# Kernel tuning notes

Hardware: AMD Instinct MI355X
Metric: run time of the kernel (lower is better)

The kernel has to match this reference:

```python
"""Hybrid decoder layer: parallel RWKV-7 time mixing and DSA-style indexer-selected sparse attention, merged by per-channel sigmoid gates (Griffin-style), followed by a dense SwiGLU FFN.

Inputs: x (BATCH, SEQ, D_MODEL) float32 plus all learned parameters.
Output: (BATCH, SEQ, D_MODEL) after one layer and the final RMSNorm.
"""
import jax, jax.numpy as jnp
from jax import lax
import numpy as np

D_MODEL = 1024
BATCH = 4
SEQ = 8192
DEPTH = 1

HEAD_DIM = 64
RWKV_HEADS = 8
RWKV_WIDTH = RWKV_HEADS * HEAD_DIM
ATT_HEADS = 8
ATT_WIDTH = ATT_HEADS * HEAD_DIM
IDX_HEADS = 8
IDX_DIM = 64
DECAY_RANK = 64
AAA_RANK = 64
GATE_RANK = 128
MAX_TOPK = 256
Q_BLOCK = 128
ROPE_THETA = 10000.0
D_FF = ((8 * D_MODEL // 3 + 255) // 256) * 256
NORM_EPS = 1e-6
LNX_EPS = 64e-5

RWKV_COLS = 3 * RWKV_WIDTH + DECAY_RANK + AAA_RANK + GATE_RANK
ATT_COLS = 3 * ATT_WIDTH
IDX_COLS = IDX_HEADS * IDX_DIM + IDX_DIM + IDX_HEADS
GATE_COLS = 2 * D_MODEL
IN_COLS = RWKV_COLS + ATT_COLS + IDX_COLS + GATE_COLS


def rmsnorm(x, g):
    xf = x.astype(jnp.float32)
    y = xf * lax.rsqrt(jnp.mean(xf * xf, axis=-1, keepdims=True) + NORM_EPS)
    return (y * g.astype(jnp.float32)).astype(x.dtype)


def rope(t):
    S, D = t.shape[1], t.shape[-1]
    half = D // 2
    inv = 1.0 / (ROPE_THETA ** (jnp.arange(half, dtype=jnp.float32) * 2.0 / D))
    ang = jnp.arange(S, dtype=jnp.float32)[:, None] * inv[None, :]
    cos = jnp.cos(ang)[None, :, None, :]
    sin = jnp.sin(ang)[None, :, None, :]
    tf = t.astype(jnp.float32)
    t1, t2 = tf[..., :half], tf[..., half:]
    return jnp.concatenate([t1 * cos - t2 * sin, t1 * sin + t2 * cos], axis=-1).astype(t.dtype)


def token_shift(p, mu):
    prev = jnp.pad(p, ((0, 0), (1, 0), (0, 0)))[:, :-1]
    return p + (prev - p) * mu


def rwkv7_mix(p, w_decay_up, w0, a_up, a0, g_up, k_k, k_a, r_k, lnx_g, lnx_b):
    B, S, _ = p.shape
    H, N = RWKV_HEADS, HEAD_DIM
    c = np.cumsum([RWKV_WIDTH, RWKV_WIDTH, RWKV_WIDTH, DECAY_RANK, AAA_RANK])
    r, k, v, wd, ad, gd = jnp.split(p, c, axis=-1)
    w = -jax.nn.softplus(-(w0 + jnp.tanh(wd) @ w_decay_up)) - 0.5
    a = jax.nn.sigmoid(a0 + ad @ a_up)
    g = jax.nn.sigmoid(gd) @ g_up
    kk = (k * k_k).reshape(B, S, H, N).astype(jnp.float32)
    kk = kk / jnp.maximum(jnp.linalg.norm(kk, axis=-1, keepdims=True), 1e-12)
    k = k * (1.0 + (a - 1.0) * k_a)
    heads = lambda t: t.reshape(B, S, H, N).astype(jnp.float32)
    r_h, k_h, v_h, a_h = heads(r), heads(k), heads(v), heads(a)
    decay = jnp.exp(-jnp.exp(heads(w)))
    tm = lambda t: jnp.moveaxis(t, 1, 0)

    def step(state, inp):
        r_t, d_t, k_t, v_t, kk_t, a_t = inp
        sa = jnp.einsum('bhij,bhj->bhi', state, -kk_t)
        state = (state * d_t[:, :, None, :]
                 + sa[..., None] * (kk_t * a_t)[:, :, None, :]
                 + v_t[..., None] * k_t[:, :, None, :])
        y_t = jnp.einsum('bhij,bhj->bhi', state, r_t)
        return state, y_t

    state0 = jnp.zeros((B, H, N, N), jnp.float32)
    _, y = lax.scan(step, state0, (tm(r_h), tm(decay), tm(k_h), tm(v_h), tm(kk), tm(a_h)))
    y = jnp.moveaxis(y, 0, 1)
    mean = jnp.mean(y, axis=-1, keepdims=True)
    var = jnp.mean(jnp.square(y - mean), axis=-1, keepdims=True)
    y = (y - mean) * lax.rsqrt(var + LNX_EPS)
    y = y * lnx_g.reshape(H, N) + lnx_b.reshape(H, N)
    bonus = jnp.sum(r_h * k_h * r_k.astype(jnp.float32), axis=-1, keepdims=True) * v_h
    y = (y + bonus).reshape(B, S, RWKV_WIDTH).astype(p.dtype)
    return y * g


def dsa_attention(q, k, v, q_idx, k_idx, w_idx):
    B, S, H, Dh = q.shape
    topk = min(MAX_TOPK, S // 4)
    nb = S // Q_BLOCK
    blk = lambda t: jnp.moveaxis(t.reshape((B, nb, Q_BLOCK) + t.shape[2:]), 1, 0)
    key_pos = jnp.arange(S)
    idx_scale = IDX_DIM ** -0.5 * IDX_HEADS ** -0.5

    def one_block(args):
        qb, qib, wib, bi = args
        t = bi * Q_BLOCK + jnp.arange(Q_BLOCK)
        sc = jax.nn.relu(jnp.einsum('bqhd,bsd->bqhs', qib, k_idx).astype(jnp.float32))
        score = jnp.einsum('bqhs,bqh->bqs', sc, wib.astype(jnp.float32)) * idx_scale
        causal = key_pos[None, None, :] <= t[None, :, None]
        score = jnp.where(causal, score, -jnp.inf)
        _, sel = lax.top_k(score, topk)
        valid = sel <= t[None, :, None]
        kg = jax.vmap(lambda kb, ib: kb[ib])(k, sel)
        vg = jax.vmap(lambda vb, ib: vb[ib])(v, sel)
        logits = jnp.einsum('bqhd,bqkhd->bqhk', qb, kg).astype(jnp.float32) * Dh ** -0.5
        logits = jnp.where(valid[:, :, None, :], logits, -jnp.inf)
        prob = jax.nn.softmax(logits, axis=-1).astype(vg.dtype)
        return jnp.einsum('bqhk,bqkhd->bqhd', prob, vg)

    out = lax.map(one_block, (blk(q), blk(q_idx), blk(w_idx), jnp.arange(nb)))
    return jnp.moveaxis(out, 0, 1).reshape(B, S, H * Dh)


def setup_inputs(seed: int = 0) -> dict:
    key = jax.random.key(seed)
    ks = jax.random.split(key, 24)
    nrm = lambda k, shape, s: jax.random.normal(k, shape, jnp.float32) * s
    return {
        "x": jax.random.normal(ks[0], (BATCH, SEQ, D_MODEL), jnp.float32),
        "norm1_g": 1.0 + nrm(ks[1], (D_MODEL,), 0.05),
        "w_in": nrm(ks[2], (D_MODEL, IN_COLS), D_MODEL ** -0.5),
        "tshift_mu": jax.random.uniform(ks[3], (RWKV_COLS,), jnp.float32),
        "w_decay_up": nrm(ks[4], (DECAY_RANK, RWKV_WIDTH), 0.5 * DECAY_RANK ** -0.5),
        "w0": nrm(ks[5], (RWKV_WIDTH,), 0.5),
        "a_up": nrm(ks[6], (AAA_RANK, RWKV_WIDTH), 0.5 * AAA_RANK ** -0.5),
        "a0": nrm(ks[7], (RWKV_WIDTH,), 0.5),
        "g_up": nrm(ks[8], (GATE_RANK, RWKV_WIDTH), GATE_RANK ** -0.5),
        "k_k": 0.85 + nrm(ks[9], (RWKV_WIDTH,), 0.05),
        "k_a": 1.0 + nrm(ks[10], (RWKV_WIDTH,), 0.05),
        "r_k": nrm(ks[11], (RWKV_HEADS, HEAD_DIM), 0.1),
        "lnx_g": 1.0 + nrm(ks[12], (RWKV_WIDTH,), 0.05),
        "lnx_b": nrm(ks[13], (RWKV_WIDTH,), 0.01),
        "w_o_rwkv": nrm(ks[14], (RWKV_WIDTH, D_MODEL), RWKV_WIDTH ** -0.5),
        "w_o_att": nrm(ks[15], (ATT_WIDTH, D_MODEL), ATT_WIDTH ** -0.5),
        "w_out": nrm(ks[16], (D_MODEL, D_MODEL), D_MODEL ** -0.5),
        "norm2_g": 1.0 + nrm(ks[17], (D_MODEL,), 0.05),
        "w_ffn_in": nrm(ks[18], (D_MODEL, 2 * D_FF), D_MODEL ** -0.5),
        "w_ffn_out": nrm(ks[19], (D_FF, D_MODEL), D_FF ** -0.5),
        "normf_g": 1.0 + nrm(ks[20], (D_MODEL,), 0.05),
    }


def reference(x, norm1_g, w_in, tshift_mu, w_decay_up, w0, a_up, a0, g_up, k_k, k_a, r_k,
              lnx_g, lnx_b, w_o_rwkv, w_o_att, w_out, norm2_g, w_ffn_in, w_ffn_out, normf_g):
    B, S, _ = x.shape
    h = x
    for _layer in range(DEPTH):
        u = rmsnorm(h, norm1_g)
        proj = u @ w_in
        c = np.cumsum([RWKV_COLS, ATT_COLS, IDX_COLS])
        p_rwkv, p_att, p_idx, p_gate = jnp.split(proj, c, axis=-1)

        y_a = rwkv7_mix(token_shift(p_rwkv, tshift_mu), w_decay_up, w0, a_up, a0, g_up,
                        k_k, k_a, r_k, lnx_g, lnx_b)

        q, k, v = jnp.split(p_att, 3, axis=-1)
        hv = lambda t: t.reshape(B, S, ATT_HEADS, HEAD_DIM)
        q, k, v = rope(hv(q)), rope(hv(k)), hv(v)
        ci = np.cumsum([IDX_HEADS * IDX_DIM, IDX_DIM])
        q_idx, k_idx, w_idx = jnp.split(p_idx, ci, axis=-1)
        q_idx = rope(q_idx.reshape(B, S, IDX_HEADS, IDX_DIM))
        k_idx = rope(k_idx[:, :, None, :])[:, :, 0, :]
        y_b = dsa_attention(q, k, v, q_idx, k_idx, w_idx)

        g_a, g_b = jnp.split(jax.nn.sigmoid(p_gate), 2, axis=-1)
        merged = g_a * (y_a @ w_o_rwkv) + g_b * (y_b @ w_o_att)
        h = h + merged @ w_out

        z = rmsnorm(h, norm2_g) @ w_ffn_in
        z_gate, z_up = jnp.split(z, 2, axis=-1)
        h = h + (jax.nn.silu(z_gate) * z_up) @ w_ffn_out
    return rmsnorm(h, normf_g)
```

## Files before the change

### kernel.hip

```cpp
#include <hip/hip_runtime.h>
#include <hip/hip_cooperative_groups.h>
#include <cstdio>
#include <cmath>
#include <cstring>
namespace cg = cooperative_groups;

typedef _Float16 half_t;
typedef _Float16 h8 __attribute__((ext_vector_type(8)));
typedef _Float16 h4 __attribute__((ext_vector_type(4)));
typedef _Float16 h2 __attribute__((ext_vector_type(2)));
typedef float f16v __attribute__((ext_vector_type(16)));
typedef float f4 __attribute__((ext_vector_type(4)));
typedef unsigned short u16;
typedef unsigned u32x4 __attribute__((ext_vector_type(4)));
typedef int i32x4 __attribute__((ext_vector_type(4)));

#define NTOK 32768
#define SEQ 8192
#define NTHREADS 512
#ifndef PROBE_DUP
#define PROBE_DUP -1
#endif
#ifndef LORA_PARTS
#define LORA_PARTS 7
// ... 91 lines not shown
    double sp = -1.0 / 1307674368000.0;
    sp = fma(sp, r2, 1.0 / 6227020800.0);
    sp = fma(sp, r2, -1.0 / 39916800.0);
    sp = fma(sp, r2, 1.0 / 362880.0);
    sp = fma(sp, r2, -1.0 / 5040.0);
    sp = fma(sp, r2, 1.0 / 120.0);
    sp = fma(sp, r2, -1.0 / 6.0);
    const double sn = fma(sp * r2, r, r);
    double cp = 1.0 / 20922789888000.0;
    cp = fma(cp, r2, -1.0 / 87178291200.0);
    cp = fma(cp, r2, 1.0 / 479001600.0);
    cp = fma(cp, r2, -1.0 / 3628800.0);
    cp = fma(cp, r2, 1.0 / 40320.0);
    cp = fma(cp, r2, -1.0 / 720.0);
    cp = fma(cp, r2, 1.0 / 24.0);
    cp = fma(cp, r2, -0.5);
    const double cs = fma(cp, r2, 1.0);
    const int q = ((int)n) & 3;
    double cc = (q & 1) ? sn : cs, ss = (q & 1) ? cs : sn;
    if (q == 1 || q == 2) cc = -cc;
    if (q == 2 || q == 3) ss = -ss;
    c = (float)cc; s = (float)ss;
}

__device__ __forceinline__ void rmsnorm_rows_f16(const float* __restrict__ x, const float* __restrict__ g, half_t* __restrict__ o) {
    const int lane = threadIdx.x & 63, wid = threadIdx.x >> 6;
    for (int row = blockIdx.x * 8 + wid; row < NTOK; row += gridDim.x * 8) {
        const f4* xr = (const f4*)(x + (size_t)row * 1024);
        f4 v[4]; float ss = 0.f;
#pragma unroll
        for (int i = 0; i < 4; ++i) { v[i] = xr[lane + 64 * i]; ss += v[i][0] * v[i][0] + v[i][1] * v[i][1] + v[i][2] * v[i][2] + v[i][3] * v[i][3]; }
        ss = wave_sum(ss);
        const float rs = rsqrtf(ss * (1.0f / 1024.0f) + 1e-6f);
#pragma unroll
        for (int i = 0; i < 4; ++i) {
            const f4 gg = ((const f4*)g)[lane + 64 * i];
            h4 w; w[0] = (half_t)(v[i][0] * rs * gg[0]); w[1] = (half_t)(v[i][1] * rs * gg[1]); w[2] = (half_t)(v[i][2] * rs * gg[2]); w[3] = (half_t)(v[i][3] * rs * gg[3]);
            *(h4*)(o + (size_t)row * 1024 + (lane + 64 * i) * 4) = w;
        }
    }
}

__device__ __forceinline__ void phase_convert(const Params& p, unsigned char* lds) {
    float* tile = (float*)lds;
    unsigned char* ws = p.ws;
    const int total = 1024 + 512 + 8 + 8 + 16 + 128 + 128 + 256 + 1408 + 704;
    for (int t = blockIdx.x; t < total; t += gridDim.x) {
        int j, r;
        if (t < 1024) { j = 0; r = t; } else if (t < 1536) { j = 1; r = t - 1024; } else if (t < 1544) { j = 2; r = t - 1536; } else if (t < 1552) { j = 3; r = t - 1544; }
        else if (t < 1568) { j = 4; r = t - 1552; } else if (t < 1696) { j = 5; r = t - 1568; } else if (t < 1824) { j = 6; r = t - 1696; } else if (t < 2080) { j = 7; r = t - 1824; }
        else if (t < 3488) { j = 8; r = t - 2080; } else { j = 9; r = t - 3488; }
        if (j == 0) conv_tile(p.in[I_WIN], 5960, 1024, 1, (half_t*)(ws + OFF_WIN), r / 64, r % 64, tile);
        else if (j == 1) conv_tile(p.in[I_WIN], 5960, 1024, 2, (half_t*)(ws + OFF_WG), r / 32, r % 32, tile);
        else if (j == 2) conv_tile(p.in[I_WDU], 512, 64, 0, (half_t*)(ws + OFF_WD), r / 8, r % 8, tile);
        else if (j == 3) conv_tile(p.in[I_AUP], 512, 64, 0, (half_t*)(ws + OFF_AUP), r / 8, r % 8, tile);
        else if (j == 4) conv_tile(p.in[I_GUP], 512, 128, 0, (half_t*)(ws + OFF_GUP), r / 8, r % 8, tile);
        else if (j == 5) conv_tile(p.in[I_WOR], 1024, 512, 0, (half_t*)(ws + OFF_WOR), r / 16, r % 16, tile);
        else if (j == 6) conv_tile(p.in[I_WOA], 1024, 512, 0, (half_t*)(ws + OFF_WOA), r / 16, r % 16, tile);
        else if (j == 7) conv_tile(p.in[I_WOUT], 1024, 1024, 0, (half_t*)(ws + OFF_WOUT), r / 16, r % 16, tile);
        else if (j == 8) conv_tile(p.in[I_WF1], 5632, 1024, 3, (half_t*)(ws + OFF_WF1), r / 88, r % 88, tile);
        else conv_tile(p.in[I_WF2], 1024, 2816, 0, (half_t*)(ws + OFF_WF2), r / 16, r % 16, tile);
    }
    float2* rope = (float2*)(ws + OFF_ROPE);
    for (int i = blockIdx.x * NTHREADS + threadIdx.x; i < SEQ * 32; i += gridDim.x * NTHREADS) {
        const int pos = i >> 5, j = i & 31;
        float c, s; sincos_d((double)pos * p.invf[j], c, s);
        rope[i] = make_float2(c, s);
    }
    rmsnorm_rows_f16(p.in[I_X], p.in[I_N1G], (half_t*)(ws + OFF_U16));
}

__device__ __forceinline__ u32x4 gload_asm(const void* p) {
    u32x4 r;
    asm volatile("global_load_dwordx4 %0, %1, off" : "=&v"(r) : "v"(p) : "memory");
    return r;
}
__device__ __forceinline__ u32x4 gload_asm_s(const void* sbase, unsigned voff) {
    u32x4 r;
    asm volatile("global_load_dwordx4 %0, %1, %2" : "=&v"(r) : "v"(voff), "s"(sbase) : "memory");
    return r;
}
template <int NJ>
__device__ __forceinline__ void gemm_main(f16v (&acc)[2][NJ], const half_t* __restrict__ A, int lda, const half_t* __restrict__ Bt, int ldb, int K, int m0, int n0, unsigned char* lds) {
    const int tid = threadIdx.x, lane = tid & 63, wid = tid >> 6, wm = wid >> 1, wn = wid & 1;
    constexpr int NB = NJ;
    constexpr int STAGE = 32768 + 64 * NJ * 128;
#pragma unroll
    for (int mi = 0; mi < 2; ++mi)
#pragma unroll
        for (int nj = 0; nj < NJ; ++nj)
#pragma unroll
            for (int e = 0; e < 16; ++e) acc[mi][nj][e] = 0.f;
    const int srow = tid >> 3, sch = tid & 7;
    const int swz_w = (sch ^ ((srow >> 1) & 7)) << 4;
    const half_t* Ag = A + (size_t)(m0 + srow) * lda + sch * 8;
    const half_t* Bg = Bt + (size_t)(n0 + srow) * ldb + sch * 8;
    u32x4 ra[4], rb[NB];
    const int nk = K >> 6;
#pragma unroll
    for (int i = 0; i < 4; ++i) ra[i] = *(const u32x4*)(Ag + (size_t)i * 64 * lda);
#pragma unroll
    for (int i = 0; i < NB; ++i) rb[i] = *(const u32x4*)(Bg + (size_t)i * 64 * ldb);
    __syncthreads();
#pragma unroll
    for (int i = 0; i < 4; ++i) *(u32x4*)(lds + (srow + 64 * i) * 128 + swz_w) = ra[i];
#pragma unroll
    for (int i = 0; i < NB; ++i) *(u32x4*)(lds + 32768 + (srow + 64 * i) * 128 + swz_w) = rb[i];
    {
        const int k0 = (nk > 1 ? 1 : 0) * 64;
#pragma unroll
        for (int i = 0; i < 4; ++i) ra[i] = *(const u32x4*)(Ag + (size_t)i * 64 * lda + k0);
#pragma unroll
        for (int i = 0; i < NB; ++i) rb[i] = *(const u32x4*)(Bg + (size_t)i * 64 * ldb + k0);
    }
    const int r31 = lane & 31, hh = lane >> 5;
    const int swz_r = (r31 >> 1) & 7;
    for (int kt = 0; kt < nk; ++kt) {
        __syncthreads();
        {
            unsigned char* nb = lds + ((kt + 1) & 1) * STAGE;
#pragma unroll
            for (int i = 0; i < 4; ++i) *(u32x4*)(nb + (srow + 64 * i) * 128 + swz_w) = ra[i];
#pragma unroll
            for (int i = 0; i < NB; ++i) *(u32x4*)(nb + 32768 + (srow + 64 * i) * 128 + swz_w) = rb[i];
            const int k0 = (kt + 2 < nk ? kt + 2 : nk - 1) * 64;
#pragma unroll
            for (int i = 0; i < 4; ++i) ra[i] = *(const u32x4*)(Ag + (size_t)i * 64 * lda + k0);
#pragma unroll
            for (int i = 0; i < NB; ++i) rb[i] = *(const u32x4*)(Bg + (size_t)i * 64 * ldb + k0);
            __builtin_amdgcn_sched_barrier(0);
        }
        const unsigned char* base = lds + (kt & 1) * STAGE;
        const unsigned char* aB = base + (wm * 64 + r31) * 128;
        const unsigned char* bB = base + 32768 + (wn * 32 * NJ + r31) * 128;
#pragma unroll
        for (int ks = 0; ks < 4; ++ks) {
            const int co = ((ks * 2 + hh) ^ swz_r) << 4;
            h8 af[2], bf[NJ];
#pragma unroll
            for (int mi = 0; mi < 2; ++mi) af[mi] = *(const h8*)(aB + mi * 32 * 128 + co);
#pragma unroll
            for (int nj = 0; nj < NJ; ++nj) bf[nj] = *(const h8*)(bB + nj * 32 * 128 + co);
#pragma unroll
            for (int mi = 0; mi < 2; ++mi)
#pragma unroll
                for (int nj = 0; nj < NJ; ++nj) acc[mi][nj] = __builtin_amdgcn_mfma_f32_32x32x16_f16(bf[nj], af[mi], acc[mi][nj], 0, 0, 0);
        }
    }
    asm volatile("s_waitcnt vmcnt(0)" ::: "memory");
}

#define XCD_TILE_LOOP(NTn) for (int L_ = (int)blockIdx.x >> 3; L_ < 16 * (NTn); L_ += (int)gridDim.x >> 3)
__device__ __forceinline__ void xcd_tile(int L, int NTn, int& mt, int& nt) {
    const int nfull = NTn >> 2, x16 = ((int)blockIdx.x & 7) * 16;
    if (L < nfull * 64) { const int q = L >> 6, r = L & 63; nt = q * 4 + ((r & 31) >> 3); mt = x16 + (r >> 5) * 8 + (r & 7); }
    else { const int r = L - nfull * 64; nt = nfull * 4 + (r >> 4); mt = x16 + (r & 15); }
}
__device__ __forceinline__ h4 pack4(float a, float b, float c, float d) { h4 w; w[0] = (half_t)a; w[1] = (half_t)b; w[2] = (half_t)c; w[3] = (half_t)d; return w; }

__device__ __forceinline__ void epi_inproj(const Params& p, f16v (&acc)[2][4], int m0, int n0) {
    const int tid = threadIdx.x, lane = tid & 63, wid = tid >> 6, wm = wid >> 1, wn = wid & 1, r31 = lane & 31, hh = lane >> 5;
    const int nb = n0 + wn * 128;
    if (nb >= 3968) return;
    unsigned char* ws = p.ws;
    const float2* rope = (const float2*)(ws + OFF_ROPE);
#pragma unroll
    for (int mi = 0; mi < 2; ++mi) {
        const int m = m0 + wm * 64 + mi * 32 + r31, pos = m & (SEQ - 1), b = m >> 13;
        if (nb < 1792) {
            half_t* dst = (half_t*)(ws + OFF_PR) + (size_t)m * 1792 + nb + hh * 4;
#pragma unroll
            for (int nj = 0; nj < 4; ++nj)
#pragma unroll
                for (int rg = 0; rg < 4; ++rg)
                    *(h4*)(dst + nj * 32 + rg * 8) = pack4(acc[mi][nj][rg * 4], acc[mi][nj][rg * 4 + 1], acc[mi][nj][rg * 4 + 2], acc[mi][nj][rg * 4 + 3]);
        } else {
#pragma unroll
            for (int hd = 0; hd < 2; ++hd) {
                const int nh = nb + hd * 64;
                half_t* dst; bool dorope = true; float sc = 1.0f;
                if (nh < 2304) { dst = (half_t*)(ws + OFF_Q) + (size_t)m * 512 + (nh - 1792); sc = 0.125f; }
                else if (nh < 2816) { dst = (half_t*)(ws + OFF_KH) + ((size_t)(b * 8 + ((nh - 2304) >> 6)) * SEQ + pos) * 64; }
                else if (nh < 3328) { dst = (half_t*)(ws + OFF_VH) + ((size_t)(b * 8 + ((nh - 2816) >> 6)) * SEQ + pos) * 64; dorope = false; }
                else if (nh < 3840) { dst = (half_t*)(ws + OFF_QI) + (size_t)m * 512 + (nh - 3328); }
                else if (nh == 3840) { dst = (half_t*)(ws + OFF_KI) + (size_t)m * 64; }
                else {
                    if (hd == 1) {
                        f4 w;
                        w[0] = acc[mi][2][0] * 0.044194173824159216f; w[1] = acc[mi][2][1] * 0.044194173824159216f;
                        w[2] = acc[mi][2][2] * 0.044194173824159216f; w[3] = acc[mi][2][3] * 0.044194173824159216f;
                        *(f4*)((float*)(ws + OFF_WI) + (size_t)m * 8 + hh * 4) = w;
                    }
                    continue;
                }
#pragma unroll
                for (int rg = 0; rg < 4; ++rg) {
                    const int d = rg * 8 + hh * 4;
                    float o1[4], o2[4];
                    if (dorope) {
                        const f4 cs0 = *(const f4*)(rope + pos * 32 + d), cs1 = *(const f4*)(rope + pos * 32 + d + 2);
                        const float c[4] = {cs0[0], cs0[2], cs1[0], cs1[2]}, s[4] = {cs0[1], cs0[3], cs1[1], cs1[3]};
#pragma unroll
                        for (int e = 0; e < 4; ++e) {
                            const float x1 = acc[mi][2 * hd][rg * 4 + e], x2 = acc[mi][2 * hd + 1][rg * 4 + e];
                            o1[e] = (x1 * c[e] - x2 * s[e]) * sc; o2[e] = (x1 * s[e] + x2 * c[e]) * sc;
                        }
                    } else {
#pragma unroll
                        for (int e = 0; e < 4; ++e) { o1[e] = acc[mi][2 * hd][rg * 4 + e]; o2[e] = acc[mi][2 * hd + 1][rg * 4 + e]; }
                    }
                    *(h4*)(dst + d) = pack4(o1[0], o1[1], o1[2], o1[3]);
                    *(h4*)(dst + d + 32) = pack4(o2[0], o2[1], o2[2], o2[3]);
                }
            }
        }
    }
}

__device__ __forceinline__ void phase_inproj(const Params& p, unsigned char* lds) {
    const half_t* A = (const half_t*)(p.ws + OFF_U16);
    const half_t* Bt = (const half_t*)(p.ws + OFF_WIN);
    XCD_TILE_LOOP(16) {
        int mt, nt; xcd_tile(L_, 16, mt, nt);
        f16v acc[2][4];
        gemm_main<4>(acc, A, 1024, Bt, 1024, 1024, mt * 256, nt * 256, lds);
        epi_inproj(p, acc, mt * 256, nt * 256);
    }
}

__device__ __forceinline__ void phase_prep(const Params& p) {
    const half_t* PR = (const half_t*)(p.ws + OFF_PR);
    half_t* LA = (half_t*)(p.ws + OFF_LA);
    const float* mu = p.in[I_MU];
    for (int i = blockIdx.x * NTHREADS + threadIdx.x; i < NTOK * 32; i += gridDim.x * NTHREADS) {
        const int m = i >> 5, c8 = (i & 31) * 8, pos = m & (SEQ - 1);
        const h8 cur = *(const h8*)(PR + (size_t)m * 1792 + 1536 + c8);
        h8 prv;
        if (pos > 0) prv = *(const h8*)(PR + (size_t)(m - 1) * 1792 + 1536 + c8);
        else {
#pragma unroll
            for (int e = 0; e < 8; ++e) prv[e] = (half_t)0.f;
        }
        h8 o;
#pragma unroll
        for (int e = 0; e < 8; ++e) {
            const float x = (float)cur[e], xp = (float)prv[e];
            const float s = x + (xp - x) * mu[1536 + c8 + e];
            float r;
            if (c8 < 64) r = tanhf(s); else if (c8 < 128) r = s; else r = sigm(s);
            o[e] = (half_t)r;
        }
        *(h8*)(LA + (size_t)m * 256 + c8) = o;
    }
}

__device__ __forceinline__ void ld_shift4(const half_t* cur, const half_t* prv, bool hasprev, const float* mu, float (&o)[4]) {
    const h4 a = *(const h4*)cur;
    h4 b;
    if (hasprev) b = *(const h4*)prv; else { b[0] = (half_t)0.f; b[1] = (half_t)0.f; b[2] = (half_t)0.f; b[3] = (half_t)0.f; }
    const f4 m4 = *(const f4*)mu;
#pragma unroll
    for (int e = 0; e < 4; ++e) { const float x = (float)a[e], xp = (float)b[e]; o[e] = x + (xp - x) * m4[e]; }
}

__device__ __forceinline__ void phase_lora(const Params& p, unsigned char* lds) {
    unsigned char* ws = p.ws;
    const half_t* LA = (const half_t*)(ws + OFF_LA);
    const half_t* PR = (const half_t*)(ws + OFF_PR);
    const int tid = threadIdx.x, lane = tid & 63, wid = tid >> 6, wm = wid >> 1, wn = wid & 1, r31 = lane & 31, hh = lane >> 5;
    if (LORA_PARTS & 1) for (int t = blockIdx.x; t < 128 * 2; t += gridDim.x) {
        const int mt = t >> 1, nt = t & 1, m0 = mt * 256, n0 = nt * 256, nb = n0 + wn * 128;
        f16v acc[2][4];
        gemm_main<4>(acc, LA, 256, (const half_t*)(ws + OFF_WD), 64, 64, m0, n0, lds);
        const float* w0 = p.in[I_W0];
#pragma unroll
        for (int mi = 0; mi < 2; ++mi) {
            const int m = m0 + wm * 64 + mi * 32 + r31, pos = m & (SEQ - 1), b = m >> 13;
#pragma unroll
            for (int nj = 0; nj < 4; ++nj)
#pragma unroll
                for (int rg = 0; rg < 4; ++rg) {
                    const int n = nb + nj * 32 + rg * 8 + hh * 4, h = n >> 6, j = n & 63;
                    const f4 w04 = *(const f4*)(w0 + n);
                    f4 dv;
#pragma unroll
                    for (int e = 0; e < 4; ++e) {
                        const float z = w04[e] + acc[mi][nj][rg * 4 + e];
                        dv[e] = __expf(-0.60653065971263342f / (1.0f + __expf(-z)));
                    }
                    *(f4*)((float*)(ws + OFF_D) + ((size_t)(b * 8 + h) * SEQ + pos) * 64 + j) = dv;
                }
        }
    }
    if (LORA_PARTS & 2) for (int t = blockIdx.x; t < 128 * 2; t += gridDim.x) {
        const int mt = t >> 1, nt = t & 1, m0 = mt * 256, n0 = nt * 256, nb = n0 + wn * 128;
        f16v acc[2][4];
        gemm_main<4>(acc, LA + 128, 256, (const half_t*)(ws + OFF_GUP), 128, 128, m0, n0, lds);
#pragma unroll
        for (int mi = 0; mi < 2; ++mi) {
            const int m = m0 + wm * 64 + mi * 32 + r31;
            half_t* G = (half_t*)(ws + OFF_G) + (size_t)m * 512 + nb + hh * 4;
#pragma unroll
            for (int nj = 0; nj < 4; ++nj)
#pragma unroll
                for (int rg = 0; rg < 4; ++rg)
                    *(h4*)(G + nj * 32 + rg * 8) = pack4(acc[mi][nj][rg * 4], acc[mi][nj][rg * 4 + 1], acc[mi][nj][rg * 4 + 2], acc[mi][nj][rg * 4 + 3]);
        }
    }
    if (LORA_PARTS & 4) for (int t = blockIdx.x; t < 128 * 4; t += gridDim.x) {
        const int mt = t >> 2, nt = t & 3, m0 = mt * 256, n0 = nt * 128;
        f16v acc[2][2];
        gemm_main<2>(acc, LA + 64, 256, (const half_t*)(ws + OFF_AUP), 64, 64, m0, n0, lds);
        const float* mu = p.in[I_MU]; const float* a0 = p.in[I_A0]; const float* kkw = p.in[I_KK]; const float* kaw = p.in[I_KA]; const float* rkw = p.in[I_RK];
        {
            const int h = (n0 >> 6) + wn;
#pragma unroll
            for (int mi = 0; mi < 2; ++mi) {
                const int m = m0 + wm * 64 + mi * 32 + r31, pos = m & (SEQ - 1), b = m >> 13;
                unsigned char* rec = (unsigned char*)p.out + ((size_t)(b * 8 + h) * SEQ + pos) * 512;
#pragma unroll
                for (int blk = 0; blk < 2; ++blk)
#pragma unroll
                    for (int rg = 0; rg < 4; ++rg) {
                        const int j = blk * 32 + rg * 8 + hh * 4, n = h * 64 + j;
                        const f4 a04 = *(const f4*)(a0 + n);
                        f4 av;
#pragma unroll
                        for (int e = 0; e < 4; ++e) av[e] = sigm(a04[e] + acc[mi][blk][rg * 4 + e]);
                        *(f4*)(rec + (j >> 2) * 32 + 16) = av;
                    }
            }
        }
        __threadfence_block();
        __syncthreads();
#pragma unroll 2
        for (int it = 0; it < 16; ++it) {
            const int idx = it * NTHREADS + tid, pair = idx >> 4, jg = idx & 15;
            const int m = m0 + (pair >> 1), h = (n0 >> 6) + (pair & 1), pos = m & (SEQ - 1), b = m >> 13, n = h * 64 + 4 * jg;
            const half_t* prow = PR + (size_t)m * 1792; const half_t* pprev = prow - 1792; const bool hp = pos > 0;
            float rs[4], ks[4], vs[4];
            ld_shift4(prow + n, pprev + n, hp, mu + n, rs);
            ld_shift4(prow + 512 + n, pprev + 512 + n, hp, mu + 512 + n, ks);
            ld_shift4(prow + 1024 + n, pprev + 1024 + n, hp, mu + 1024 + n, vs);
            unsigned char* rec = (unsigned char*)p.out + ((size_t)(b * 8 + h) * SEQ + pos) * 512 + jg * 32;
            const f4 av = *(const f4*)(rec + 16);
            const f4 kk4 = *(const f4*)(kkw + n), ka4 = *(const f4*)(kaw + n), rk4 = *(const f4*)(rkw + n);
            float kkr[4], kp[4], ss = 0.f, rka = 0.f;
#pragma unroll
            for (int e = 0; e < 4; ++e) {
                kkr[e] = ks[e] * kk4[e]; ss += kkr[e] * kkr[e];
                kp[e] = ks[e] * (1.0f + (av[e] - 1.0f) * ka4[e]);
                rka += rs[e] * kp[e] * rk4[e];
            }
            ss = rowsum16(ss); rka = rowsum16(rka);
            const float inv = 1.0f / fmaxf(sqrtf(ss), 1e-12f);
            h8 w0v, w1v;
#pragma unroll
            for (int e = 0; e < 4; ++e) {
                const float kk = kkr[e] * inv;
                w0v[e] = (half_t)rs[e]; w0v[4 + e] = (half_t)kp[e];
                w1v[e] = (half_t)kk; w1v[4 + e] = (half_t)(kk * av[e]);
            }
            *(h8*)rec = w0v;
            *(h8*)(rec + 16) = w1v;
            *(h4*)((half_t*)(ws + OFF_VS) + (size_t)m * 512 + n) = pack4(vs[0], vs[1], vs[2], vs[3]);
            if (jg == 0) ((float*)(ws + OFF_RK))[(size_t)m * 8 + h] = rka;
        }
    }
}

struct ScanIn { f4 d; u32x4 h0, h1; h2 v; };
__device__ __forceinline__ void phase_scan(const Params& p) {
    const int lane = threadIdx.x & 63, wid = threadIdx.x >> 6;
    const int jg = lane & 15, sub = lane >> 4;
    if (wid >= 4) return;
    {
        const int u = (int)blockIdx.x * 4 + wid;
        const int bh = u >> 3, rgp = u & 7, b = bh >> 3, h = bh & 7, i = rgp * 8 + sub * 2;
        const f4* Dp = (const f4*)(p.ws + OFF_D) + (size_t)bh * SEQ * 16 + jg;
        const u32x4* Hp = (const u32x4*)p.out + (size_t)bh * SEQ * 32 + jg * 2;
        const half_t* Vp = (const half_t*)(p.ws + OFF_VS) + (size_t)b * SEQ * 512 + h * 64 + i;
        float* Yp = (float*)(p.ws + OFF_YRAW) + (size_t)b * SEQ * 512 + h * 64 + i;
        float a0 = 0.f, a1 = 0.f, a2 = 0.f, a3 = 0.f, b0 = 0.f, b1 = 0.f, b2 = 0.f, b3 = 0.f;
        ScanIn A[4], Bf[4], C[4];
#define SCAN_LOAD(buf, tb) { _Pragma("unroll") for (int q = 0; q < 4; ++q) { int tt = (tb) + q; tt = tt < SEQ ? tt : SEQ - 1; \
            buf[q].d = Dp[(size_t)tt * 16]; buf[q].h0 = Hp[(size_t)tt * 32]; buf[q].h1 = Hp[(size_t)tt * 32 + 1]; buf[q].v = *(const h2*)(Vp + (size_t)tt * 512); } }
#define SCAN_STEP(buf, tb) { float ya[4], yb[4]; _Pragma("unroll") for (int q = 0; q < 4; ++q) { \
            const h8 x0 = *(const h8*)&buf[q].h0, x1 = *(const h8*)&buf[q].h1; const f4 d = buf[q].d; \
            const float va = (float)buf[q].v[0], vb = (float)buf[q].v[1]; \
            const float k0 = (float)x1[0], k1 = (float)x1[1], k2 = (float)x1[2], k3 = (float)x1[3]; \
            const float g0 = (float)x1[4], g1 = (float)x1[5], g2 = (float)x1[6], g3 = (float)x1[7]; \
            const float r0 = (float)x0[0], r1 = (float)x0[1], r2 = (float)x0[2], r3 = (float)x0[3]; \
            const float p0 = (float)x0[4], p1 = (float)x0[5], p2 = (float)x0[6], p3 = (float)x0[7]; \
            float sa = (a0 * k0 + a1 * k1) + (a2 * k2 + a3 * k3), sb = (b0 * k0 + b1 * k1) + (b2 * k2 + b3 * k3); \
            sa += dppf<0x128>(sa); sb += dppf<0x128>(sb); sa += dppf<0x124>(sa); sb += dppf<0x124>(sb); \
            sa += dppf<0x122>(sa); sb += dppf<0x122>(sb); sa += dppf<0x121>(sa); sb += dppf<0x121>(sb); \
            a0 = (a0 * d[0] + va * p0) - sa * g0; a1 = (a1 * d[1] + va * p1) - sa * g1; a2 = (a2 * d[2] + va * p2) - sa * g2; a3 = (a3 * d[3] + va * p3) - sa * g3; \
            b0 = (b0 * d[0] + vb * p0) - sb * g0; b1 = (b1 * d[1] + vb * p1) - sb * g1; b2 = (b2 * d[2] + vb * p2) - sb * g2; b3 = (b3 * d[3] + vb * p3) - sb * g3; \
            float y1 = (a0 * r0 + a1 * r1) + (a2 * r2 + a3 * r3), y2 = (b0 * r0 + b1 * r1) + (b2 * r2 + b3 * r3); \
            y1 += dppf<0x128>(y1); y2 += dppf<0x128>(y2); y1 += dppf<0x124>(y1); y2 += dppf<0x124>(y2); \
            y1 += dppf<0x122>(y1); y2 += dppf<0x122>(y2); y1 += dppf<0x121>(y1); y2 += dppf<0x121>(y2); \
            ya[q] = y1; yb[q] = y2; } \
            if (jg == 0) { _Pragma("unroll") for (int q = 0; q < 4; ++q) if ((tb) + q < SEQ) *(float2*)(Yp + (size_t)((tb) + q) * 512) = make_float2(ya[q], yb[q]); } }
        SCAN_LOAD(A, 0); SCAN_LOAD(Bf, 4);
        for (int t0 = 0; t0 < SEQ; t0 += 12) {
            SCAN_LOAD(C, t0 + 8);
            SCAN_STEP(A, t0);
            SCAN_LOAD(A, t0 + 12);
            SCAN_STEP(Bf, t0 + 4);
            SCAN_LOAD(Bf, t0 + 16);
            SCAN_STEP(C, t0 + 8);
        }
#undef SCAN_LOAD
#undef SCAN_STEP
    }
}

__device__ __forceinline__ unsigned fkey(float f) { const unsigned u = __float_as_uint(f); return (u & 0x80000000u) ? ~u : (u | 0x80000000u); }

#define HSTRIDE 2112
__device__ __forceinline__ void phase_indexer(const Params& p, unsigned char* lds, int blk0, int nblk) {
    unsigned* S = (unsigned*)lds;
    unsigned* hist = (unsigned*)(lds + 131072);
    int* misc = (int*)(lds + 131072 + 2 * HSTRIDE * 4);
    unsigned char* ws = p.ws;
    const half_t* QI = (const half_t*)(ws + OFF_QI);
    const half_t* KI = (const half_t*)(ws + OFF_KI);
    const float* WI = (const float*)(ws + OFF_WI);
    u16* SEL = (u16*)(ws + OFF_SEL);
    const int tid = threadIdx.x, lane = tid & 63, wid = tid >> 6, r31 = lane & 31, hh = lane >> 5;
    const int bx = (int)blockIdx.x - blk0;
    if (bx < 0 || bx >= nblk) return;
    const int hr = (r31 >> 2) & 1, ir = (r31 & 3) + 4 * (r31 >> 3), qr = 2 * hr + (ir >> 3), hdr = ir & 7;
    h8 afn[4]; f4 wn0, wn1, wn2, wn3;
#define IDX_FETCH(task_) { const int tk_ = (task_) < 8192 ? (task_) : bx; const int r0_ = (tk_ & 3) * SEQ + (tk_ >> 2) * 4; \
        const half_t* qp_ = QI + (size_t)(r0_ + qr) * 512 + hdr * 64 + 8 * hh; \
        _Pragma("unroll") for (int ks = 0; ks < 4; ++ks) afn[ks] = *(const h8*)(qp_ + ks * 16); \
        wn0 = *(const f4*)(WI + (size_t)(r0_ + 2 * hh) * 8); wn1 = *(const f4*)(WI + (size_t)(r0_ + 2 * hh) * 8 + 4); \
        wn2 = *(const f4*)(WI + (size_t)(r0_ + 2 * hh + 1) * 8); wn3 = *(const f4*)(WI + (size_t)(r0_ + 2 * hh + 1) * 8 + 4); }
    IDX_FETCH(bx)
    for (int task = bx; task < 8192; task += nblk) {
        const int b = task & 3, t0 = (task >> 2) * 4, row0 = b * SEQ + t0;
        u16* sel = SEL + (size_t)row0 * 256;
        h8 af[4];
#pragma unroll
        for (int ks = 0; ks < 4; ++ks) af[ks] = afn[ks];
        const f4 wa0 = wn0, wa1 = wn1, wb0 = wn2, wb1 = wn3;
        if (t0 < 256) {
            for (int idx = tid; idx < 1024; idx += NTHREADS) { const int q = idx >> 8, j = idx & 255; sel[idx] = (j <= t0 + q) ? (u16)j : (u16)0xFFFF; }
            IDX_FETCH(task + nblk)
            continue;
        }
        const int nc = (t0 + 4 + 31) >> 5, nn = nc * 32;
        const int ta = t0 + 2 * hh, tb = ta + 1;
        const half_t* kbase = KI + (size_t)b * SEQ * 64 + 8 * hh;
        {
            h8 bA[4][4], bB[4][4];
#define SC_LOAD(buf, cs) { _Pragma("unroll") for (int u = 0; u < 4; ++u) { int c = (cs) + 8 * u; c = c < nc ? c : nc - 1; const half_t* kp = kbase + (size_t)(c * 32 + r31) * 64; \
                _Pragma("unroll") for (int ks = 0; ks < 4; ++ks) buf[u][ks] = *(const h8*)(kp + ks * 16); } }
#define SC_PROC(buf, cs) { _Pragma("unroll") for (int u = 0; u < 4; ++u) { const int c = (cs) + 8 * u; if (c < nc) { const int s = c * 32 + r31; \
                f16v acc; _Pragma("unroll") for (int e = 0; e < 16; ++e) acc[e] = 0.f; \
                _Pragma("unroll") for (int ks = 0; ks < 4; ++ks) acc = __builtin_amdgcn_mfma_f32_32x32x16_f16(af[ks], buf[u][ks], acc, 0, 0, 0); \
                float sa0 = 0.f, sa1 = 0.f, sb0 = 0.f, sb1 = 0.f; \
                _Pragma("unroll") for (int e = 0; e < 4; ++e) { sa0 += wa0[e] * fmaxf(acc[e], 0.f); sa1 += wa1[e] * fmaxf(acc[4 + e], 0.f); sb0 += wb0[e] * fmaxf(acc[8 + e], 0.f); sb1 += wb1[e] * fmaxf(acc[12 + e], 0.f); } \
                S[(2 * hh) * 8192 + s] = (s <= ta) ? fkey(sa0 + sa1) : 0u; S[(2 * hh + 1) * 8192 + s] = (s <= tb) ? fkey(sb0 + sb1) : 0u; } } }
            SC_LOAD(bA, wid)
            for (int c0 = wid; c0 < nc; c0 += 64) {
                SC_LOAD(bB, c0 + 32)
                SC_PROC(bA, c0)
                SC_LOAD(bA, c0 + 64)
                SC_PROC(bB, c0 + 32)
            }
#undef SC_LOAD
#undef SC_PROC
        }
        IDX_FETCH(task + nblk)
        __syncthreads();
        unsigned T0 = 0, T1 = 0, T2 = 0, T3 = 0, pmask = 0; int k0 = 256, k1 = 256, k2 = 256, k3 = 256;
#pragma unroll 1
        for (int pass = 0; pass < 3; ++pass) {
            const int shift = pass == 0 ? 21 : (pass == 1 ? 10 : 0);
            const unsigned dmask = pass == 2 ? 1023u : 2047u;
            for (int i = tid; i < 2 * HSTRIDE; i += NTHREADS) hist[i] = 0u;
            __syncthreads();
            for (int s = tid; s < nn; s += NTHREADS) {
                const unsigned key0 = S[s], key1 = S[8192 + s], key2 = S[16384 + s], key3 = S[24576 + s];
                if ((key0 & pmask) == T0) { const unsigned bin = (key0 >> shift) & dmask; atomicAdd(&hist[bin + (bin >> 5)], 1u); }
                if ((key1 & pmask) == T1) { const unsigned bin = (key1 >> shift) & dmask; atomicAdd(&hist[bin + (bin >> 5)], 65536u); }
                if ((key2 & pmask) == T2) { const unsigned bin = (key2 >> shift) & dmask; atomicAdd(&hist[HSTRIDE + bin + (bin >> 5)], 1u); }
                if ((key3 & pmask) == T3) { const unsigned bin = (key3 >> shift) & dmask; atomicAdd(&hist[HSTRIDE + bin + (bin >> 5)], 65536u); }
            }
            __syncthreads();
            if (wid < 4) {
                const unsigned* hb = hist + (wid >> 1) * HSTRIDE + 33 * lane;
                const int sh = (wid & 1) * 16;
                const int kl = wid == 0 ? k0 : (wid == 1 ? k1 : (wid == 2 ? k2 : k3));
                int tot = 0;
#pragma unroll 8
                for (int i = 0; i < 32; ++i) tot += (int)((hb[i] >> sh) & 0xFFFFu);
                int v = tot;
#pragma unroll
                for (int off = 1; off < 64; off <<= 1) { const int o = __shfl_down(v, off); if (lane + off < 64) v += o; }
                const int sufx = v - tot;
                const unsigned long long fb = __ballot(sufx < kl && kl <= sufx + tot);
                const int L = (int)__builtin_ctzll(fb);
                const int kk = kl - __builtin_amdgcn_readlane(sufx, L);
                const unsigned cw = lane < 32 ? hist[(wid >> 1) * HSTRIDE + 33 * L + lane] : 0u;
                const int c = (int)((cw >> sh) & 0xFFFFu);
                int ci = c;
#pragma unroll
                for (int off = 1; off < 64; off <<= 1) { const int o = __shfl_down(ci, off); if (lane + off < 64) ci += o; }
                const int cx = ci - c;
                if (cx < kk && kk <= cx + c) { misc[2 * wid] = 32 * L + lane; misc[2 * wid + 1] = kk - cx; misc[8 + wid] = (c == kk - cx) ? 1 : 0; }
            }
            __syncthreads();
            T0 |= (unsigned)misc[0] << shift; k0 = misc[1];
            T1 |= (unsigned)misc[2] << shift; k1 = misc[3];
            T2 |= (unsigned)misc[4] << shift; k2 = misc[5];
            T3 |= (unsigned)misc[6] << shift; k3 = misc[7];
            pmask |= dmask << shift;
            if (pass == 1 && (misc[8] & misc[9] & misc[10] & misc[11])) break;
        }
        const int cl = (((nn + 7) >> 3) + 63) & ~63;
        const int slo = wid * cl, shi = min(nn, slo + cl);
        int* cnt = misc + 32;
        {
            int cg0 = 0, cg1 = 0, cg2 = 0, cg3 = 0, ce0 = 0, ce1 = 0, ce2 = 0, ce3 = 0;
            for (int sb0 = slo; sb0 < shi; sb0 += 64) {
                const int s = sb0 + lane; const bool in = s < shi;
                const unsigned x0 = in ? (S[s] & pmask) : 0u, x1 = in ? (S[8192 + s] & pmask) : 0u, x2 = in ? (S[16384 + s] & pmask) : 0u, x3 = in ? (S[24576 + s] & pmask) : 0u;
                cg0 += __popcll(__ballot(x0 > T0)); ce0 += __popcll(__ballot(x0 == T0));
                cg1 += __popcll(__ballot(x1 > T1)); ce1 += __popcll(__ballot(x1 == T1));
                cg2 += __popcll(__ballot(x2 > T2)); ce2 += __popcll(__ballot(x2 == T2));
                cg3 += __popcll(__ballot(x3 > T3)); ce3 += __popcll(__ballot(x3 == T3));
            }
            if (lane == 0) {
                cnt[(0 * 8 + wid) * 2] = cg0; cnt[(0 * 8 + wid) * 2 + 1] = ce0; cnt[(1 * 8 + wid) * 2] = cg1; cnt[(1 * 8 + wid) * 2 + 1] = ce1;
                cnt[(2 * 8 + wid) * 2] = cg2; cnt[(2 * 8 + wid) * 2 + 1] = ce2; cnt[(3 * 8 + wid) * 2] = cg3; cnt[(3 * 8 + wid) * 2 + 1] = ce3;
            }
        }
        __syncthreads();
        {
            const unsigned long long ltmask = (1ull << lane) - 1ull;
            int og0 = 0, og1 = 0, og2 = 0, og3 = 0, oe0 = 0, oe1 = 0, oe2 = 0, oe3 = 0;
#pragma unroll
            for (int w = 0; w < 8; ++w) if (w < wid) {
                og0 += cnt[(0 * 8 + w) * 2]; oe0 += cnt[(0 * 8 + w) * 2 + 1]; og1 += cnt[(1 * 8 + w) * 2]; oe1 += cnt[(1 * 8 + w) * 2 + 1];
                og2 += cnt[(2 * 8 + w) * 2]; oe2 += cnt[(2 * 8 + w) * 2 + 1]; og3 += cnt[(3 * 8 + w) * 2]; oe3 += cnt[(3 * 8 + w) * 2 + 1];
            }
#define WR1(q, xq, Tq, kq, og, oe) { const bool gt = xq > Tq, eq = xq == Tq; const unsigned long long bg = __ballot(gt), be = __ballot(eq); u16* so = sel + q * 256; \
                if (gt) { const int pos = og + __popcll(bg & ltmask); if (pos < 256) so[pos] = (u16)s; } \
                if (eq) { const int rk = oe + __popcll(be & ltmask); if (rk < kq) so[(256 - kq) + rk] = (u16)s; } \
                og += __popcll(bg); oe += __popcll(be); }
            for (int sb0 = slo; sb0 < shi; sb0 += 64) {
                const int s = sb0 + lane; const bool in = s < shi;
                const unsigned x0 = in ? (S[s] & pmask) : 0u, x1 = in ? (S[8192 + s] & pmask) : 0u, x2 = in ? (S[16384 + s] & pmask) : 0u, x3 = in ? (S[24576 + s] & pmask) : 0u;
                WR1(0, x0, T0, k0, og0, oe0) WR1(1, x1, T1, k1, og1, oe1) WR1(2, x2, T2, k2, og2, oe2) WR1(3, x3, T3, k3, og3, oe3)
            }
#undef WR1
        }
        __syncthreads();
    }
}

__device__ __forceinline__ void phase_post(const Params& p) {
    unsigned char* ws = p.ws;
    const float* YR = (const float*)(ws + OFF_YRAW);
    const half_t* VS = (const half_t*)(ws + OFF_VS);
    const half_t* G = (const half_t*)(ws + OFF_G);
    const float* RK = (const float*)(ws + OFF_RK);
    half_t* YA = (half_t*)(ws + OFF_D);
    const float* lg = p.in[I_LNG]; const float* lb = p.in[I_LNB];
    for (int i = blockIdx.x * NTHREADS + threadIdx.x; i < NTOK * 128; i += gridDim.x * NTHREADS) {
        const int m = i >> 7, n = (i & 127) * 4, h = n >> 6;
        const f4 y = *(const f4*)(YR + (size_t)m * 512 + n);
        const float mean = rowsum16(y[0] + y[1] + y[2] + y[3]) * (1.0f / 64.0f);
        const float d0 = y[0] - mean, d1 = y[1] - mean, d2 = y[2] - mean, d3 = y[3] - mean;
        const float var = rowsum16(d0 * d0 + d1 * d1 + d2 * d2 + d3 * d3) * (1.0f / 64.0f);
        const float rs = rsqrtf(var + 64e-5f);
        const f4 g4 = *(const f4*)(lg + n), b4 = *(const f4*)(lb + n);
        const h4 v4 = *(const h4*)(VS + (size_t)m * 512 + n), gg = *(const h4*)(G + (size_t)m * 512 + n);
        const float rk = RK[(size_t)m * 8 + h];
        const float o0 = (d0 * rs * g4[0] + b4[0] + rk * (float)v4[0]) * (float)gg[0];
        const float o1 = (d1 * rs * g4[1] + b4[1] + rk * (float)v4[1]) * (float)gg[1];
        const float o2 = (d2 * rs * g4[2] + b4[2] + rk * (float)v4[2]) * (float)gg[2];
        const float o3 = (d3 * rs * g4[3] + b4[3] + rk * (float)v4[3]) * (float)gg[3];
        *(h4*)(YA + (size_t)m * 512 + n) = pack4(o0, o1, o2, o3);
    }
}

__device__ __forceinline__ float dot8h(const h8 a, const h8 b) {
#if __has_builtin(__builtin_amdgcn_fdot2)
    float d = 0.f;
    d = __builtin_amdgcn_fdot2((h2){a[0], a[1]}, (h2){b[0], b[1]}, d, false);
    d = __builtin_amdgcn_fdot2((h2){a[2], a[3]}, (h2){b[2], b[3]}, d, false);
    d = __builtin_amdgcn_fdot2((h2){a[4], a[5]}, (h2){b[4], b[5]}, d, false);
    d = __builtin_amdgcn_fdot2((h2){a[6], a[7]}, (h2){b[6], b[7]}, d, false);
    return d;
#else
    float d = 0.f;
#pragma unroll
    for (int e = 0; e < 8; ++e) d += (float)a[e] * (float)b[e];
    return d;
#endif
}

__device__ __forceinline__ void phase_attn(const Params& p, unsigned char* lds, int blk0, int nblk) {
    unsigned char* ws = p.ws;
    const half_t* Q = (const half_t*)(ws + OFF_Q);
    const half_t* KH = (const half_t*)(ws + OFF_KH);
    const half_t* VH = (const half_t*)(ws + OFF_VH);
    const u16* SEL = (const u16*)(ws + OFF_SEL);
// ... 301 lines not shown
```

Before: 4.598 ms.

## Store indexer keys in MFMA-fragment layout and remap tile and scan block assignment

The in-projection epilogue now writes the indexer key vectors in a layout that matches the MFMA B-fragment order. The indexer can then load each 32-key chunk with contiguous, lane-coalesced 16-byte reads instead of 128-byte-strided row reads. The GEMM tile mapping is simplified to a per-XCD column-major walk, and scan work units are remapped so blocks on the same XCD share (batch, head) streams. The scan also gets an unclamped fast-path load loop. The new layout must stay consistent with every other reader of the key buffer, and the remapping changes L2 locality across XCDs.

```diff
diff --git a/kernel.hip b/kernel.hip
--- a/kernel.hip
+++ b/kernel.hip
@@ -267,9 +267,8 @@
 
 #define XCD_TILE_LOOP(NTn) for (int L_ = (int)blockIdx.x >> 3; L_ < 16 * (NTn); L_ += (int)gridDim.x >> 3)
 __device__ __forceinline__ void xcd_tile(int L, int NTn, int& mt, int& nt) {
-    const int nfull = NTn >> 2, x16 = ((int)blockIdx.x & 7) * 16;
-    if (L < nfull * 64) { const int q = L >> 6, r = L & 63; nt = q * 4 + ((r & 31) >> 3); mt = x16 + (r >> 5) * 8 + (r & 7); }
-    else { const int r = L - nfull * 64; nt = nfull * 4 + (r >> 4); mt = x16 + (r & 15); }
+    const int per = 8 * NTn, mh = L / per, rem = L - mh * per;
+    nt = rem >> 3; mt = ((int)blockIdx.x & 7) * 16 + mh * 8 + (rem & 7);
 }
 __device__ __forceinline__ h4 pack4(float a, float b, float c, float d) { h4 w; w[0] = (half_t)a; w[1] = (half_t)b; w[2] = (half_t)c; w[3] = (half_t)d; return w; }
 
@@ -293,12 +292,12 @@
 #pragma unroll
             for (int hd = 0; hd < 2; ++hd) {
                 const int nh = nb + hd * 64;
-                half_t* dst; bool dorope = true; float sc = 1.0f;
+                half_t* dst; bool dorope = true, kifrag = false; float sc = 1.0f;
                 if (nh < 2304) { dst = (half_t*)(ws + OFF_Q) + (size_t)m * 512 + (nh - 1792); sc = 0.125f; }
                 else if (nh < 2816) { dst = (half_t*)(ws + OFF_KH) + ((size_t)(b * 8 + ((nh - 2304) >> 6)) * SEQ + pos) * 64; }
                 else if (nh < 3328) { dst = (half_t*)(ws + OFF_VH) + ((size_t)(b * 8 + ((nh - 2816) >> 6)) * SEQ + pos) * 64; dorope = false; }
                 else if (nh < 3840) { dst = (half_t*)(ws + OFF_QI) + (size_t)m * 512 + (nh - 3328); }
-                else if (nh == 3840) { dst = (half_t*)(ws + OFF_KI) + (size_t)m * 64; }
+                else if (nh == 3840) { dst = (half_t*)(ws + OFF_KI); kifrag = true; }
                 else {
                     if (hd == 1) {
                         f4 w;
@@ -324,8 +323,15 @@
 #pragma unroll
                         for (int e = 0; e < 4; ++e) { o1[e] = acc[mi][2 * hd][rg * 4 + e]; o2[e] = acc[mi][2 * hd + 1][rg * 4 + e]; }
                     }
-                    *(h4*)(dst + d) = pack4(o1[0], o1[1], o1[2], o1[3]);
-                    *(h4*)(dst + d + 32) = pack4(o2[0], o2[1], o2[2], o2[3]);
+                    if (kifrag) {
+                        const size_t cb = (size_t)(m >> 5) * 4, rr = (size_t)(m & 31);
+                        const int da = d, db = d + 32;
+                        *(h4*)(dst + (((cb + (da >> 4)) * 64 + ((da >> 3) & 1) * 32 + rr) * 8 + (da & 7))) = pack4(o1[0], o1[1], o1[2], o1[3]);
+                        *(h4*)(dst + (((cb + (db >> 4)) * 64 + ((db >> 3) & 1) * 32 + rr) * 8 + (db & 7))) = pack4(o2[0], o2[1], o2[2], o2[3]);
+                    } else {
+                        *(h4*)(dst + d) = pack4(o1[0], o1[1], o1[2], o1[3]);
+                        *(h4*)(dst + d + 32) = pack4(o2[0], o2[1], o2[2], o2[3]);
+                    }
                 }
             }
         }
@@ -490,8 +496,8 @@
     const int jg = lane & 15, sub = lane >> 4;
     if (wid >= 4) return;
     {
-        const int u = (int)blockIdx.x * 4 + wid;
-        const int bh = u >> 3, rgp = u & 7, b = bh >> 3, h = bh & 7, i = rgp * 8 + sub * 2;
+        const int xj = (int)blockIdx.x >> 3;
+        const int bh = ((int)blockIdx.x & 7) + 8 * (xj >> 1), rgp = (xj & 1) * 4 + wid, b = bh >> 3, h = bh & 7, i = rgp * 8 + sub * 2;
         const f4* Dp = (const f4*)(p.ws + OFF_D) + (size_t)bh * SEQ * 16 + jg;
         const u32x4* Hp = (const u32x4*)p.out + (size_t)bh * SEQ * 32 + jg * 2;
         const half_t* Vp = (const half_t*)(p.ws + OFF_VS) + (size_t)b * SEQ * 512 + h * 64 + i;
@@ -517,8 +523,19 @@
             y1 += dppf<0x122>(y1); y2 += dppf<0x122>(y2); y1 += dppf<0x121>(y1); y2 += dppf<0x121>(y2); \
             ya[q] = y1; yb[q] = y2; } \
             if (jg == 0) { _Pragma("unroll") for (int q = 0; q < 4; ++q) if ((tb) + q < SEQ) *(float2*)(Yp + (size_t)((tb) + q) * 512) = make_float2(ya[q], yb[q]); } }
+#define SCAN_LOADF(buf, tb) { const f4* dq_ = Dp + (size_t)(tb) * 16; const u32x4* hq_ = Hp + (size_t)(tb) * 32; const half_t* vq_ = Vp + (size_t)(tb) * 512; \
+            _Pragma("unroll") for (int q = 0; q < 4; ++q) { buf[q].d = dq_[q * 16]; buf[q].h0 = hq_[q * 32]; buf[q].h1 = hq_[q * 32 + 1]; buf[q].v = *(const h2*)(vq_ + q * 512); } }
         SCAN_LOAD(A, 0); SCAN_LOAD(Bf, 4);
-        for (int t0 = 0; t0 < SEQ; t0 += 12) {
+        int t0 = 0;
+        for (; t0 + 24 <= SEQ; t0 += 12) {
+            SCAN_LOADF(C, t0 + 8);
+            SCAN_STEP(A, t0);
+            SCAN_LOADF(A, t0 + 12);
+            SCAN_STEP(Bf, t0 + 4);
+            SCAN_LOADF(Bf, t0 + 16);
+            SCAN_STEP(C, t0 + 8);
+        }
+        for (; t0 < SEQ; t0 += 12) {
             SCAN_LOAD(C, t0 + 8);
             SCAN_STEP(A, t0);
             SCAN_LOAD(A, t0 + 12);
@@ -526,6 +543,7 @@
             SCAN_LOAD(Bf, t0 + 16);
             SCAN_STEP(C, t0 + 8);
         }
+#undef SCAN_LOADF
 #undef SCAN_LOAD
 #undef SCAN_STEP
     }
@@ -568,11 +586,11 @@
         }
         const int nc = (t0 + 4 + 31) >> 5, nn = nc * 32;
         const int ta = t0 + 2 * hh, tb = ta + 1;
-        const half_t* kbase = KI + (size_t)b * SEQ * 64 + 8 * hh;
+        const half_t* kbase = KI + (size_t)b * SEQ * 64 + (size_t)lane * 8;
         {
             h8 bA[4][4], bB[4][4];
-#define SC_LOAD(buf, cs) { _Pragma("unroll") for (int u = 0; u < 4; ++u) { int c = (cs) + 8 * u; c = c < nc ? c : nc - 1; const half_t* kp = kbase + (size_t)(c * 32 + r31) * 64; \
-                _Pragma("unroll") for (int ks = 0; ks < 4; ++ks) buf[u][ks] = *(const h8*)(kp + ks * 16); } }
+#define SC_LOAD(buf, cs) { _Pragma("unroll") for (int u = 0; u < 4; ++u) { int c = (cs) + 8 * u; c = c < nc ? c : nc - 1; const half_t* kp = kbase + (size_t)c * 2048; \
+                _Pragma("unroll") for (int ks = 0; ks < 4; ++ks) buf[u][ks] = *(const h8*)(kp + ks * 512); } }
 #define SC_PROC(buf, cs) { _Pragma("unroll") for (int u = 0; u < 4; ++u) { const int c = (cs) + 8 * u; if (c < nc) { const int s = c * 32 + r31; \
                 f16v acc; _Pragma("unroll") for (int e = 0; e < 16; ++e) acc[e] = 0.f; \
                 _Pragma("unroll") for (int ks = 0; ks < 4; ++ks) acc = __builtin_amdgcn_mfma_f32_32x32x16_f16(af[ks], buf[u][ks], acc, 0, 0, 0); \
```

New measurement: 4.406 ms. 4.2% less time.
